# Kernel optimization log

Hardware: AMD Instinct MI355X
Metric: run time of the kernel (lower is better)

Reference implementation:

```python
import math
import jax, jax.numpy as jnp
from jax import lax

D_MODEL = 1024
BATCH = 8
SEQ = 2048
DEPTH = 1
DEC_BATCH = 128
DEC_SEQ = 1

D_LRU = D_MODEL // 2
D_S5 = D_MODEL - D_LRU
D_MIX = D_LRU + D_S5
LRU_HEADS = 8
LRU_HEAD_DIM = D_LRU // LRU_HEADS
CONV_W = 4
LRU_C = 8.0
S5_GROUP = 16
S5_GROUPS = D_S5 // S5_GROUP
S5_STATE = 64
D_FF = int(math.ceil(8 * D_MODEL / 3 / 256)) * 256
EPS = 1e-6
DT_MIN = 1e-3
DT_MAX = 1e-1


F32 = jnp.float32


def rmsnorm(x, g):
    x32 = x.astype(F32)
    y = x32 * lax.rsqrt(jnp.mean(x32 * x32, axis=-1, keepdims=True) + EPS)
    return y * g.astype(F32)


def _real_combine(l, r):
    a_l, b_l = l
    a_r, b_r = r
    return a_l * a_r, a_r * b_l + b_r


def linear_scan(a, b, h0):
    a_cum, h = lax.associative_scan(_real_combine, (a, b), axis=1)
    return h + a_cum * h0[:, None]


def _complex_combine(l, r):
    ar_l, ai_l, br_l, bi_l = l
    ar_r, ai_r, br_r, bi_r = r
    ar = ar_l * ar_r - ai_l * ai_r
    ai = ar_l * ai_r + ai_l * ar_r
    br = ar_r * br_l - ai_r * bi_l + br_r
    bi = ar_r * bi_l + ai_r * br_l + bi_r
    return ar, ai, br, bi


def complex_linear_scan(ar, ai, br, bi, h0r, h0i):
    cr, ci, hr, hi = lax.associative_scan(_complex_combine, (ar, ai, br, bi), axis=1)
    h0r_ = h0r[:, None]
    h0i_ = h0i[:, None]
    return hr + cr * h0r_ - ci * h0i_, hi + cr * h0i_ + ci * h0r_


def rg_lru(xc, h0, wa, ba, wx, bx, lam):
    B, T, _ = xc.shape
    xh = xc.reshape(B, T, LRU_HEADS, LRU_HEAD_DIM)
    r = jax.nn.sigmoid(jnp.einsum('bthi,hij->bthj', xh, wa.astype(F32)).reshape(B, T, D_LRU) + ba.astype(F32))
    i = jax.nn.sigmoid(jnp.einsum('bthi,hij->bthj', xh, wx.astype(F32)).reshape(B, T, D_LRU) + bx.astype(F32))
    log_a = LRU_C * r * jax.nn.log_sigmoid(lam.astype(F32))
    a = jnp.exp(log_a)
    mult = jnp.sqrt(-jnp.expm1(2.0 * log_a))
    hs = linear_scan(a, mult * (i * xc), h0.astype(F32))
    return hs, hs[:, -1]


def s5_layer(u, h0r, h0i, lam_re, lam_im, log_dt, b_re, b_im, c_re, c_im, d, w_glu):
    B, T, _ = u.shape
    ug = u.reshape(B, T, S5_GROUPS, S5_GROUP)
    lr = lam_re.astype(F32)
    li = lam_im.astype(F32)
    dt = jnp.exp(log_dt.astype(F32))[:, None]
    mag = jnp.exp(lr * dt)
    ab_r = mag * jnp.cos(li * dt)
    ab_i = mag * jnp.sin(li * dt)
    den = lr * lr + li * li
    fr = ((ab_r - 1.0) * lr + ab_i * li) / den
    fi = (ab_i * lr - (ab_r - 1.0) * li) / den
    br32 = b_re.astype(F32)
    bi32 = b_im.astype(F32)
    bb_r = fr[..., None] * br32 - fi[..., None] * bi32
    bb_i = fr[..., None] * bi32 + fi[..., None] * br32
    bu_r = jnp.einsum('btgc,gnc->btgn', ug, bb_r)
    bu_i = jnp.einsum('btgc,gnc->btgn', ug, bb_i)
    ar = jnp.broadcast_to(ab_r, bu_r.shape)
    ai = jnp.broadcast_to(ab_i, bu_i.shape)
    hr, hi = complex_linear_scan(ar, ai, bu_r, bu_i, h0r.astype(F32), h0i.astype(F32))
    y = jnp.einsum('btgn,gcn->btgc', hr, c_re.astype(F32)) - jnp.einsum('btgn,gcn->btgc', hi, c_im.astype(F32))
    y = y.reshape(B, T, D_S5) + d.astype(F32) * u
    z = jax.nn.gelu(y) @ w_glu.astype(F32)
    za, zb = jnp.split(z, 2, axis=-1)
    return za * jax.nn.sigmoid(zb), hr[:, -1], hi[:, -1]


def decoder_layer(x, c, conv_buf, lru_h0, s5_h0r, s5_h0i, p):
    T = x.shape[1]
    mod = jax.nn.silu(c.astype(F32)) @ p['ada_w'].astype(F32) + p['ada_b'].astype(F32)
    sh1, sc1, g1, sh2, sc2, g2 = jnp.split(mod[:, None, :], 6, axis=-1)

    hn = rmsnorm(x, p['norm1_g']) * (1.0 + sc1) + sh1
    proj = hn @ p['w_in'].astype(F32)
    lru_x = proj[..., :D_LRU]
    lru_gate = proj[..., D_LRU:2 * D_LRU]
    s5_u = proj[..., 2 * D_LRU:]

    xc_full = jnp.concatenate([conv_buf.astype(F32), lru_x], axis=1)
    conv_w = p['conv_w'].astype(F32)
    conv = p['conv_b'].astype(F32) + sum(conv_w[k] * xc_full[:, k:k + T] for k in range(CONV_W))
    new_conv = xc_full[:, -(CONV_W - 1):]
    hs, lru_last = rg_lru(conv, lru_h0, p['lru_wa'], p['lru_ba'], p['lru_wx'], p['lru_bx'], p['lru_lambda'])
    lru_out = hs * jax.nn.gelu(lru_gate)

    s5_out, s5_r, s5_i = s5_layer(s5_u, s5_h0r, s5_h0i, p['s5_lambda_re'], p['s5_lambda_im'], p['s5_log_dt'],
                                  p['s5_b_re'], p['s5_b_im'], p['s5_c_re'], p['s5_c_im'], p['s5_d'], p['s5_w_glu'])

    merged = jnp.concatenate([rmsnorm(lru_out, p['g_lru_out']), rmsnorm(s5_out, p['g_s5_out'])], axis=-1)
    x32 = x.astype(F32) + g1 * (merged @ p['w_out'].astype(F32))

    hn2 = rmsnorm(x32, p['norm2_g']) * (1.0 + sc2) + sh2
    ffn = (jax.nn.silu(hn2 @ p['ffn_w_gate'].astype(F32)) * (hn2 @ p['ffn_w_up'].astype(F32))) @ p['ffn_w_down'].astype(F32)
    x32 = x32 + g2 * ffn
    return x32.astype(x.dtype), new_conv, lru_last, s5_r, s5_i


def setup_inputs(seed: int = 0) -> dict:
    key = jax.random.key(seed)
    ks = jax.random.split(key, 40)
    nrm = lambda k, shape, s: jax.random.normal(k, shape, F32) * s
    u = jax.random.uniform(ks[12], (DEPTH, D_LRU), F32, 0.9, 0.999)
    s = u ** (1.0 / LRU_C)
    lru_lambda = jnp.log(s) - jnp.log1p(-s)
    n_idx = jnp.arange(S5_STATE, dtype=F32)
    s5_lambda_re = -0.5 + nrm(ks[13], (DEPTH, S5_GROUPS, S5_STATE), 0.01)
    s5_lambda_im = math.pi * n_idx + nrm(ks[14], (DEPTH, S5_GROUPS, S5_STATE), 0.01)
    s5_log_dt = jax.random.uniform(ks[15], (DEPTH, S5_GROUPS), F32, math.log(DT_MIN), math.log(DT_MAX))
    return {
        'x_prompt': nrm(ks[0], (BATCH, SEQ, D_MODEL), 1.0),
        'x_sample': nrm(ks[1], (DEC_BATCH, DEC_SEQ, D_MODEL), 1.0),
        'state_conv': nrm(ks[2], (DEPTH, DEC_BATCH, CONV_W - 1, D_LRU), 1.0),
        'state_lru': nrm(ks[3], (DEPTH, DEC_BATCH, D_LRU), 0.5),
        'state_s5_re': nrm(ks[4], (DEPTH, DEC_BATCH, S5_GROUPS, S5_STATE), 0.5),
        'state_s5_im': nrm(ks[5], (DEPTH, DEC_BATCH, S5_GROUPS, S5_STATE), 0.5),
        'c_prompt': nrm(ks[6], (BATCH, D_MODEL), 1.0),
        'c_sample': nrm(ks[7], (DEC_BATCH, D_MODEL), 1.0),
        'ada_w': nrm(ks[8], (DEPTH, D_MODEL, 6 * D_MODEL), 0.5 * D_MODEL ** -0.5),
        'ada_b': nrm(ks[9], (DEPTH, 6 * D_MODEL), 0.01),
        'norm1_g': 1.0 + nrm(ks[10], (DEPTH, D_MODEL), 0.01),
        'w_in': nrm(ks[11], (DEPTH, D_MODEL, 2 * D_LRU + D_S5), D_MODEL ** -0.5),
        'conv_w': nrm(ks[16], (DEPTH, CONV_W, D_LRU), CONV_W ** -0.5),
        'conv_b': nrm(ks[17], (DEPTH, D_LRU), 0.01),
        'lru_wa': nrm(ks[18], (DEPTH, LRU_HEADS, LRU_HEAD_DIM, LRU_HEAD_DIM), LRU_HEAD_DIM ** -0.5),
        'lru_ba': nrm(ks[19], (DEPTH, D_LRU), 0.01),
        'lru_wx': nrm(ks[20], (DEPTH, LRU_HEADS, LRU_HEAD_DIM, LRU_HEAD_DIM), LRU_HEAD_DIM ** -0.5),
        'lru_bx': nrm(ks[21], (DEPTH, D_LRU), 0.01),
        'lru_lambda': lru_lambda,
        's5_lambda_re': s5_lambda_re,
        's5_lambda_im': s5_lambda_im,
        's5_log_dt': s5_log_dt,
        's5_b_re': nrm(ks[22], (DEPTH, S5_GROUPS, S5_STATE, S5_GROUP), (2 * S5_GROUP) ** -0.5),
        's5_b_im': nrm(ks[23], (DEPTH, S5_GROUPS, S5_STATE, S5_GROUP), (2 * S5_GROUP) ** -0.5),
        's5_c_re': nrm(ks[24], (DEPTH, S5_GROUPS, S5_GROUP, S5_STATE), (2 * S5_STATE) ** -0.5),
        's5_c_im': nrm(ks[25], (DEPTH, S5_GROUPS, S5_GROUP, S5_STATE), (2 * S5_STATE) ** -0.5),
        's5_d': nrm(ks[26], (DEPTH, D_S5), 1.0),
        's5_w_glu': nrm(ks[27], (DEPTH, D_S5, 2 * D_S5), D_S5 ** -0.5),
        'g_lru_out': 1.0 + nrm(ks[28], (DEPTH, D_LRU), 0.01),
        'g_s5_out': 1.0 + nrm(ks[29], (DEPTH, D_S5), 0.01),
        'w_out': nrm(ks[30], (DEPTH, D_MIX, D_MODEL), D_MIX ** -0.5),
        'norm2_g': 1.0 + nrm(ks[31], (DEPTH, D_MODEL), 0.01),
        'ffn_w_gate': nrm(ks[32], (DEPTH, D_MODEL, D_FF), D_MODEL ** -0.5),
        'ffn_w_up': nrm(ks[33], (DEPTH, D_MODEL, D_FF), D_MODEL ** -0.5),
        'ffn_w_down': nrm(ks[34], (DEPTH, D_FF, D_MODEL), D_FF ** -0.5),
        'final_norm_g': 1.0 + nrm(ks[35], (D_MODEL,), 0.01),
    }


def reference(x_prompt, x_sample, state_conv, state_lru, state_s5_re, state_s5_im, c_prompt, c_sample,
              ada_w, ada_b, norm1_g, w_in, conv_w, conv_b, lru_wa, lru_ba, lru_wx, lru_bx, lru_lambda,
              s5_lambda_re, s5_lambda_im, s5_log_dt, s5_b_re, s5_b_im, s5_c_re, s5_c_im, s5_d, s5_w_glu,
              g_lru_out, g_s5_out, w_out, norm2_g, ffn_w_gate, ffn_w_up, ffn_w_down, final_norm_g):
    bp = x_prompt.shape[0]
    yp = x_prompt
    ys = x_sample
    conv_p, lru_p, s5r_p, s5i_p = [], [], [], []
    conv_s, lru_s, s5r_s, s5i_s = [], [], [], []
    for l in range(DEPTH):
        p = dict(ada_w=ada_w[l], ada_b=ada_b[l], norm1_g=norm1_g[l], w_in=w_in[l], conv_w=conv_w[l],
                 conv_b=conv_b[l], lru_wa=lru_wa[l], lru_ba=lru_ba[l], lru_wx=lru_wx[l], lru_bx=lru_bx[l],
                 lru_lambda=lru_lambda[l], s5_lambda_re=s5_lambda_re[l], s5_lambda_im=s5_lambda_im[l],
                 s5_log_dt=s5_log_dt[l], s5_b_re=s5_b_re[l], s5_b_im=s5_b_im[l], s5_c_re=s5_c_re[l],
                 s5_c_im=s5_c_im[l], s5_d=s5_d[l], s5_w_glu=s5_w_glu[l], g_lru_out=g_lru_out[l],
                 g_s5_out=g_s5_out[l], w_out=w_out[l], norm2_g=norm2_g[l], ffn_w_gate=ffn_w_gate[l],
                 ffn_w_up=ffn_w_up[l], ffn_w_down=ffn_w_down[l])
        yp, cp, hp, rp, ip = decoder_layer(
            yp, c_prompt,
            jnp.zeros((bp, CONV_W - 1, D_LRU), F32), jnp.zeros((bp, D_LRU), F32),
            jnp.zeros((bp, S5_GROUPS, S5_STATE), F32), jnp.zeros((bp, S5_GROUPS, S5_STATE), F32), p)
        ys, cs, hs, rs, is_ = decoder_layer(
            ys, c_sample, state_conv[l], state_lru[l], state_s5_re[l], state_s5_im[l], p)
        conv_p.append(cp); lru_p.append(hp); s5r_p.append(rp); s5i_p.append(ip)
        conv_s.append(cs); lru_s.append(hs); s5r_s.append(rs); s5i_s.append(is_)
    y_prompt = rmsnorm(yp, final_norm_g).astype(x_prompt.dtype)
    y_sample = rmsnorm(ys, final_norm_g).astype(x_sample.dtype)
    conv_prompt = jnp.stack(conv_p, 0).astype(state_conv.dtype)
    lru_prompt = jnp.stack(lru_p, 0).astype(state_lru.dtype)
    s5_re_prompt = jnp.stack(s5r_p, 0).astype(state_s5_re.dtype)
    s5_im_prompt = jnp.stack(s5i_p, 0).astype(state_s5_im.dtype)
    conv_sample = jnp.stack(conv_s, 0).astype(state_conv.dtype)
    lru_sample = jnp.stack(lru_s, 0).astype(state_lru.dtype)
# ... rest of the reference not shown
```

## Files before the change

kernel.hip:

```cpp
#include <hip/hip_runtime.h>
#include <hip/hip_cooperative_groups.h>
#include <cstdio>
#include <cstdint>
namespace cg = cooperative_groups;
namespace pg8 {
#define PG8_LAS __attribute__((address_space(3)))
typedef unsigned short bf16_t;
typedef short bf16x8 __attribute__((ext_vector_type(8)));
typedef float f32x4 __attribute__((ext_vector_type(4)));
typedef unsigned u32x4 __attribute__((ext_vector_type(4)));
constexpr int BM = 256, BK = 64, HALF = 128, HTB = HALF * BK * 2  , STAGE_BYTES = 8 * HTB, NXCD = 8, WGM = 8;

__host__ __device__ __forceinline__ int lds_byte(int r, int c) { const int st = (r >> 4) * 2 + (c >> 5), rr = r & 15, cc = c & 31, ob = rr * 64 + cc * 2; return st * 1024 + (ob ^ (((ob >> 9) & 1) << 5)); }
__host__ __device__ __forceinline__ void stage_rc(int b, int& R, int& C) { const int st = b / 1024, sb = b % 1024, swz = sb ^ (((sb >> 9) & 1) << 5); R = (st >> 1) * 16 + swz / 64; C = (st & 1) * 32 + (swz % 64) / 2; }
__host__ __device__ __forceinline__ int perm32(int rho) { const int n = rho >> 4, i = rho & 15; return 8 * (i >> 2) + 4 * n + (i & 3); }

struct Unit { int pm, pn, kt0, nkt, kind, slice; };
struct Gemm { const bf16_t* A; const bf16_t* Bt; int M, N, K; };

struct StaticOrder {
    int nM, nN, nwg, G, c;
    __host__ __device__ __forceinline__ void init(int M, int N, int G_, int c_) { nM = M / BM; nN = N / BM; nwg = nM * nN; G = G_; c = c_; }
    __host__ __device__ __forceinline__ bool next(int i, Unit& u) const {
        const long L = (long)i * G + c; if (L >= nwg) return false;
// ... 48 lines not shown
    S.a_ready(cur);
    if constexpr (SP2) {
        PG8_STAGE(PG8_SB(0, 0), cB, voffB); PG8_STAGE(PG8_SB(0, 1), cB + hstep, voffB); PG8_STAGE(PG8_SA(0, 0), cA, voffA); PG8_STAGE(PG8_SA(0, 1), cA + hstep, voffA);
        if (wr == 1) PG8_BAR;
        PG8_WAIT_V(2); PG8_BAR;
        PG8_STAGE(PG8_SB(1, 0), cB + kstep, voffB); PG8_STAGE(PG8_SA(1, 0), cA + kstep, voffA); PG8_STAGE(PG8_SB(1, 1), cB + hstep + kstep, voffB);
        PG8_WAIT_V(6); PG8_BAR;
    } else {
        PG8_STAGE(PG8_SB(0, 0), cB, voffB); PG8_STAGE(PG8_SA(0, 0), cA, voffA); PG8_STAGE(PG8_SB(0, 1), cB + hstep, voffB); PG8_STAGE(PG8_SA(0, 1), cA + hstep, voffA);
        if (wr == 1) PG8_BAR;
        PG8_WAIT_V(4); PG8_BAR;
        PG8_STAGE(PG8_SB(1, 0), cB + kstep, voffB); PG8_STAGE(PG8_SA(1, 0), cA + kstep, voffA); PG8_STAGE(PG8_SB(1, 1), cB + hstep + kstep, voffB);
        PG8_WAIT_V(6); PG8_BAR;
    }
    for (;;) {
        const bool has_next = S.next(ui + 1, nxt);
        const char* nA = has_next ? (const char*)g.A + (size_t)nxt.pm * tstep + (size_t)nxt.kt0 * kstep : cA; const char* nB = has_next ? (const char*)g.Bt + (size_t)nxt.pn * tstep + (size_t)nxt.kt0 * kstep : cB;
        const int nt = cur.nkt;
        for (int t = 0; t < nt; t += 2) {
            const bool last = (t == nt - 2);
            const char* a1 = cA + (size_t)(t + 1) * kstep;
            const char* a2 = last ? nA : cA + (size_t)(t + 2) * kstep; const char* b2 = last ? nB : cB + (size_t)(t + 2) * kstep;
            const char* a3 = a2 + kstep; const char* b3 = b2 + kstep;
            if (last && has_next) S.a_ready(nxt);
            if constexpr (SP2) {
            PG8_LDB(B0, 0, 0); PG8_LDB(B1, 0, 1); PG8_SCHED; PG8_LDA(At, 0, 0); PG8_STAGE(PG8_SA(1, 1), a1 + hstep, voffA);
            PG8_WAIT_V(8); PG8_WAIT_L(0); PG8_BAR; PG8_MMA(0, 0, At, B0); PG8_MMA(0, 1, At, B1); PG8_BAR; PG8_SCHED;
            PG8_LDA(At, 0, 1); PG8_STAGE(PG8_SB(0, 0), b2, voffB); PG8_STAGE(PG8_SB(0, 1), b2 + hstep, voffB); PG8_STAGE(PG8_SA(0, 0), a2, voffA);
            PG8_WAIT_V(8); PG8_WAIT_L(0); PG8_BAR; PG8_MMA(1, 0, At, B0); PG8_MMA(1, 1, At, B1); PG8_BAR; PG8_SCHED;
            PG8_LDB(B0, 1, 0); PG8_LDB(B1, 1, 1); PG8_SCHED; PG8_LDA(At, 1, 0); PG8_STAGE(PG8_SA(0, 1), a2 + hstep, voffA);
            PG8_WAIT_V(8); PG8_WAIT_L(0); PG8_BAR; PG8_MMA(0, 0, At, B0); PG8_MMA(0, 1, At, B1); PG8_BAR; PG8_SCHED;
            PG8_LDA(At, 1, 1); PG8_STAGE(PG8_SB(1, 0), b3, voffB); PG8_STAGE(PG8_SB(1, 1), b3 + hstep, voffB); PG8_STAGE(PG8_SA(1, 0), a3, voffA);
            PG8_WAIT_V(8); PG8_WAIT_L(0); PG8_BAR; PG8_MMA(1, 0, At, B0); PG8_MMA(1, 1, At, B1); PG8_BAR; PG8_SCHED;
            } else {
            PG8_LDB(B0, 0, 0); PG8_SCHED; PG8_LDA(At, 0, 0); PG8_STAGE(PG8_SA(1, 1), a1 + hstep, voffA);
            PG8_WAIT_L(8); PG8_BAR; PG8_WAIT_L(0); PG8_MMA(0, 0, At, B0); PG8_BAR; PG8_SCHED;
            PG8_LDB(B1, 0, 1); PG8_STAGE(PG8_SB(0, 0), b2, voffB);
            PG8_BAR; PG8_WAIT_L(0); PG8_MMA(0, 1, At, B1); PG8_BAR;
            PG8_LDA(At, 0, 1); PG8_STAGE(PG8_SA(0, 0), a2, voffA);
            PG8_BAR; PG8_WAIT_L(0); PG8_MMA(1, 0, At, B0); PG8_BAR; PG8_SCHED;
            PG8_STAGE(PG8_SB(0, 1), b2 + hstep, voffB);
            PG8_WAIT_V(6); PG8_BAR; PG8_MMA(1, 1, At, B1); PG8_BAR;
            PG8_LDB(B0, 1, 0); PG8_SCHED; PG8_LDA(At, 1, 0); PG8_STAGE(PG8_SA(0, 1), a2 + hstep, voffA);
            PG8_WAIT_L(8); PG8_BAR; PG8_WAIT_L(0); PG8_MMA(0, 0, At, B0); PG8_BAR; PG8_SCHED;
            PG8_LDB(B1, 1, 1); PG8_STAGE(PG8_SB(1, 0), b3, voffB);
            PG8_BAR; PG8_WAIT_L(0); PG8_MMA(0, 1, At, B1); PG8_BAR;
            PG8_LDA(At, 1, 1); PG8_STAGE(PG8_SA(1, 0), a3, voffA);
            PG8_BAR; PG8_WAIT_L(0); PG8_MMA(1, 0, At, B0); PG8_BAR; PG8_SCHED;
            PG8_STAGE(PG8_SB(1, 1), b3 + hstep, voffB);
            PG8_WAIT_V(6); PG8_BAR; PG8_MMA(1, 1, At, B1); PG8_BAR;
            }
        }
        if constexpr (ALIGN_EPI) { if (wr == 0) PG8_BAR; }
        if constexpr (!Epi::AFTER_DRAIN) { E(acc, cur, wr, wc, fr, fq); S.done(cur); }
        if (!has_next) break;
#pragma unroll
        for (int a = 0; a < 2; ++a)
#pragma unroll
            for (int b = 0; b < 2; ++b)
#pragma unroll
                for (int m = 0; m < 4; ++m)
#pragma unroll
                    for (int n = 0; n < 2; ++n) acc[a][b][m][n] = (f32x4){0.f, 0.f, 0.f, 0.f};
        cur = nxt; cA = nA; cB = nB; ++ui;
        if constexpr (ALIGN_EPI) { if (wr == 1) PG8_BAR; }
    }
    PG8_WAIT_V(0);
    if constexpr (!ALIGN_EPI) { if (wr == 0) PG8_BAR; }
    PG8_BAR;
    if constexpr (Epi::AFTER_DRAIN) { E.fused(acc, cur, wr, wc, fr, fq, lds, wid, lane); S.done(cur); }
#undef PG8_SA
#undef PG8_SB
#undef PG8_STAGE
#undef PG8_LDA
#undef PG8_LDB
#undef PG8_MMA
#undef PG8_WAIT_V
#undef PG8_WAIT_L
#undef PG8_BAR
#undef PG8_SCHED
}
}

#define LAS __attribute__((address_space(3)))
typedef unsigned short bf16;
typedef float f32x4 __attribute__((ext_vector_type(4)));
typedef float f32x2 __attribute__((ext_vector_type(2)));
typedef short bf16x8 __attribute__((ext_vector_type(8)));
typedef unsigned u32x4 __attribute__((ext_vector_type(4)));
typedef unsigned u32x2 __attribute__((ext_vector_type(2)));

constexpr int DM = 1024, NBP = 8, SEQ = 2048, MPR = NBP * SEQ, NBS = 128, MTOK = MPR + NBS, MPAD = 16640;
constexpr int DL = 512, NPROJ = 1536, NMOD = 6144, NBT = NBP + NBS, DFF = 2816;
constexpr int LCH = 64, NCH = SEQ / LCH;
constexpr int SCH = 16;
constexpr int SL = 16, SNCH = SEQ / SL, SROWS = NBP * SNCH;
constexpr float EPS = 1e-6f;
constexpr int NPHASE = 13;

constexpr size_t O_Y = 0, O_CONVP = (size_t)MTOK * DM, O_LRUP = O_CONVP + 8 * 3 * 512, O_S5RP = O_LRUP + 8 * 512, O_S5IP = O_S5RP + 8 * 32 * 64,
                 O_CONVS = O_S5IP + 8 * 32 * 64, O_LRUS = O_CONVS + 128 * 3 * 512, O_S5RS = O_LRUS + 128 * 512, O_S5IS = O_S5RS + 128 * 32 * 64, O_END = O_S5IS + 128 * 32 * 64;

constexpr size_t HM = 1u << 19;
constexpr size_t WS_WIN = 2 * HM, WS_WGLU = 8 * HM, WS_WOUT = 10 * HM, WS_WGU = 14 * HM, WS_WDN = 36 * HM  , WS_MOD = 48 * HM  ,
                 WS_TF = 56 * HM  , WS_E = 68 * HM  , WS_TAB = 72 * HM, WS_AGG = 74 * HM  ,
                 WS_XN = 80 * HM  , WS_LRUX = 146 * HM  , WS_GATE = 211 * HM  ,
                 WS_S5U = 244 * HM  , WS_HLOC = 277 * HM  , WS_CUM = 342 * HM, WS_GY = 407 * HM  ,
                 WS_SK = 440 * HM  , WS_HIN = 472 * HM  , WS_HB = 244 * HM  , WS_PART = 488 * HM  , WS_END = 512 * HM;
constexpr size_t T_ABAR = 0, T_A16 = 4096, T_BBR = 8192, T_BBI = 8192 + 32768;

struct KArgs { const float* in[36]; float* out; unsigned char* ws; int lo, hi; };

struct Ctx {
    const float* const* in; float* out; unsigned char* ws;
    __device__ __forceinline__ const float* I(int i) const { return in[i]; }
    __device__ __forceinline__ bf16* WIN() const { return (bf16*)(ws + WS_WIN); }
    __device__ __forceinline__ bf16* WGLU() const { return (bf16*)(ws + WS_WGLU); }
    __device__ __forceinline__ bf16* WOUT() const { return (bf16*)(ws + WS_WOUT); }
    __device__ __forceinline__ bf16* WGU() const { return (bf16*)(ws + WS_WGU); }
    __device__ __forceinline__ bf16* WDN() const { return (bf16*)(ws + WS_WDN); }
    __device__ __forceinline__ float* MOD() const { return (float*)(ws + WS_MOD); }
    __device__ __forceinline__ bf16* TF() const { return (bf16*)(ws + WS_TF); }
    __device__ __forceinline__ bf16* EM() const { return (bf16*)(ws + WS_E); }
    __device__ __forceinline__ float* TAB() const { return (float*)(ws + WS_TAB); }
    __device__ __forceinline__ f32x2* AGG() const { return (f32x2*)(ws + WS_AGG); }
    __device__ __forceinline__ bf16* XN() const { return (bf16*)(ws + WS_XN); }
    __device__ __forceinline__ bf16* MERGED() const { return (bf16*)(ws + WS_XN); }
    __device__ __forceinline__ float* LRUX() const { return (float*)(ws + WS_LRUX); }
    __device__ __forceinline__ bf16* XN2() const { return (bf16*)(ws + WS_LRUX); }
    __device__ __forceinline__ bf16* GATE() const { return (bf16*)(ws + WS_GATE); }
    __device__ __forceinline__ bf16* S5U() const { return (bf16*)(ws + WS_S5U); }
    __device__ __forceinline__ float* HLOC() const { return (float*)(ws + WS_HLOC); }
    __device__ __forceinline__ float* S5OUT() const { return (float*)(ws + WS_HLOC); }
    __device__ __forceinline__ float* CUM() const { return (float*)(ws + WS_CUM); }
    __device__ __forceinline__ bf16* GY() const { return (bf16*)(ws + WS_GY); }
    __device__ __forceinline__ float* SK() const { return (float*)(ws + WS_SK); }
    __device__ __forceinline__ bf16* HIN() const { return (bf16*)(ws + WS_HIN); }
    __device__ __forceinline__ bf16* HB() const { return (bf16*)(ws + WS_HB); }
    __device__ __forceinline__ float* PART() const { return (float*)(ws + WS_PART); }
};

#define LDS_WAIT() asm volatile("s_waitcnt lgkmcnt(0)" ::: "memory")
__device__ __forceinline__ unsigned pk2(float lo, float hi) { return pg8::cvt_pk_bf16(lo, hi); }
__device__ __forceinline__ float bf2f(unsigned b) { return __uint_as_float(b << 16); }
__device__ __forceinline__ float bflo(unsigned w) { return __uint_as_float(w << 16); }
__device__ __forceinline__ float bfhi(unsigned w) { return __uint_as_float(w & 0xffff0000u); }
__device__ __forceinline__ float wave_sum(float v) {
#pragma unroll
    for (int o = 1; o < 64; o <<= 1) v += __shfl_xor(v, o);
    return v;
}
__device__ __forceinline__ float sigm(float v) { return __builtin_amdgcn_rcpf(1.f + __builtin_amdgcn_exp2f(-1.44269504089f * v)); }
__device__ __forceinline__ float gelu_tanh(float x) { const float u = (-1.5957691216f * 1.44269504089f) * (x + 0.044715f * x * x * x); return x * __builtin_amdgcn_rcpf(1.f + __builtin_amdgcn_exp2f(u)); }
__device__ __forceinline__ int mod_row(int row) { return row < MPR ? (row >> 11) : (NBP + row - MPR); }
__device__ __forceinline__ u32x4 pack8(f32x4 a, f32x4 b) { u32x4 w; w.x = pk2(a[0], a[1]); w.y = pk2(a[2], a[3]); w.z = pk2(b[0], b[1]); w.w = pk2(b[2], b[3]); return w; }

struct Sched2 {
    pg8::StaticOrder so; int nkt_full, n_extra, ex_nn, ex_nkt;
    __device__ __forceinline__ void init(int N, int K, int G, int c, int ex_nkt_) { so.init(MPR, N, G, c); nkt_full = K / 64; ex_nn = N / 256; ex_nkt = ex_nkt_; n_extra = ex_nn * (nkt_full / ex_nkt_); }
    __device__ __forceinline__ bool next(int i, pg8::Unit& u) const {
        const long L = (long)i * so.G + so.c;
// ... 34 lines not shown
    }
};
struct EpiGlu {
    static constexpr bool PERM = true, AFTER_DRAIN = false; float* o; float* part;
    __device__ __forceinline__ void operator()(const f32x4 (&acc)[2][2][4][2], const pg8::Unit& u, int wr, int wc, int fr, int fq) const {
        if (u.kind == 2) { store_partial(acc, u, wr, wc, fr, fq, part); return; }
        const int col = u.pn * 128 + wc * 32 + 8 * fq;
#pragma unroll
        for (int ai = 0; ai < 2; ++ai)
#pragma unroll
            for (int m = 0; m < 4; ++m) { const int row = u.pm * 256 + ai * 128 + wr * 64 + m * 16 + fr; if (row >= MTOK) continue;
#pragma unroll
                for (int n = 0; n < 2; ++n) { const f32x4 a = acc[ai][0][m][n], b = acc[ai][1][m][n]; f32x4 s;
#pragma unroll
                    for (int i = 0; i < 4; ++i) s[i] = a[i] * sigm(b[i]);
                    *(f32x4*)(o + (size_t)row * 512 + col + 4 * n) = s; } }
    }
};
template <int GOFF> struct EpiRes {
    static constexpr bool PERM = true, AFTER_DRAIN = false; const float* xp; const float* xs; const float* mod; float* out; float* part;
    __device__ __forceinline__ void operator()(const f32x4 (&acc)[2][2][4][2], const pg8::Unit& u, int wr, int wc, int fr, int fq) const {
        if (u.kind == 2) { store_partial(acc, u, wr, wc, fr, fq, part); return; }
        const int colt = u.pn * 256 + wc * 32 + 8 * fq;
#pragma unroll
        for (int ai = 0; ai < 2; ++ai)
#pragma unroll
            for (int m = 0; m < 4; ++m) { const int row = u.pm * 256 + ai * 128 + wr * 64 + m * 16 + fr; if (row >= MTOK) continue;
                const float* gp = mod + (size_t)mod_row(row) * NMOD + GOFF; float* op = out + (size_t)row * DM;
                const float* bp = xp ? (row < MPR ? xp + (size_t)row * DM : xs + (size_t)(row - MPR) * DM) : op;
#pragma unroll
                for (int bj = 0; bj < 2; ++bj)
#pragma unroll
                    for (int n = 0; n < 2; ++n) { const int c = colt + bj * 128 + 4 * n; const f32x4 x4 = *(const f32x4*)(bp + c), g4 = *(const f32x4*)(gp + c);
                        *(f32x4*)(op + c) = x4 + g4 * acc[ai][bj][m][n]; } }
    }
};
struct EpiSwiglu {
    static constexpr bool PERM = true, AFTER_DRAIN = false; bf16* h;
    __device__ __forceinline__ void operator()(const f32x4 (&acc)[2][2][4][2], const pg8::Unit& u, int wr, int wc, int fr, int fq) const {
        const int col = u.pn * 128 + wc * 32 + 8 * fq;
#pragma unroll
        for (int ai = 0; ai < 2; ++ai)
#pragma unroll
            for (int m = 0; m < 4; ++m) { const int row = u.pm * 256 + ai * 128 + wr * 64 + m * 16 + fr; if (row >= MTOK) continue;
                f32x4 s[2];
#pragma unroll
                for (int n = 0; n < 2; ++n) { const f32x4 a = acc[ai][0][m][n], b = acc[ai][1][m][n];
#pragma unroll
                    for (int i = 0; i < 4; ++i) s[n][i] = a[i] * sigm(a[i]) * b[i]; }
                *(u32x4*)(h + (size_t)row * DFF + col) = pack8(s[0], s[1]); }
    }
};

__device__ __forceinline__ void transpose_item(const float* W, int ldw, int k0, int n0, bf16* WT, int K, int drow0, LAS bf16* scr, int lane) {
    const int lr = lane >> 4, lc = lane & 15;
    f32x4 v[16];
#pragma unroll
    for (int i = 0; i < 16; ++i) v[i] = *(const f32x4*)(W + (size_t)(k0 + lr + 4 * i) * ldw + n0 + 4 * lc);
#pragma unroll
    for (int i = 0; i < 16; ++i) { u32x2 p; p.x = pk2(v[i].x, v[i].y); p.y = pk2(v[i].z, v[i].w); *(LAS u32x2*)(scr + (lr + 4 * i) * 68 + 4 * lc) = p; }
    LDS_WAIT();
    const int kc = lane & 7;
#pragma unroll
    for (int j = 0; j < 8; ++j) { const int n = (lane >> 3) + 8 * j; const LAS bf16* sp = scr + (8 * kc) * 68 + n;
        u32x4 o; o.x = (unsigned)sp[0] | ((unsigned)sp[68] << 16); o.y = (unsigned)sp[2 * 68] | ((unsigned)sp[3 * 68] << 16);
        o.z = (unsigned)sp[4 * 68] | ((unsigned)sp[5 * 68] << 16); o.w = (unsigned)sp[6 * 68] | ((unsigned)sp[7 * 68] << 16);
        *(u32x4*)(WT + (size_t)(drow0 + n) * K + k0 + 8 * kc) = o; }
    LDS_WAIT();
}
__device__ __forceinline__ void transpose_dispatch(const Ctx& cx, int it, LAS bf16* scr, int lane) {
    if (it < 384) { const int kb = it / 24, nb = it % 24; transpose_item(cx.I(11), NPROJ, 64 * kb, 64 * nb, cx.WIN(), DM, 64 * nb, scr, lane); return; } it -= 384;
    if (it < 128) { const int kb = it / 16, nb = it % 16, n0 = 64 * nb; const int dr = 256 * ((n0 & 511) >> 7) + 128 * (n0 >> 9) + (n0 & 127);
        transpose_item(cx.I(27), 1024, 64 * kb, n0, cx.WGLU(), 512, dr, scr, lane); return; } it -= 128;
    if (it < 256) { const int kb = it / 16, nb = it % 16; transpose_item(cx.I(30), DM, 64 * kb, 64 * nb, cx.WOUT(), DM, 64 * nb, scr, lane); return; } it -= 256;
    if (it < 704) { const int kb = it / 44, nb = it % 44, n0 = 64 * nb; transpose_item(cx.I(32), DFF, 64 * kb, n0, cx.WGU(), DM, 256 * (n0 >> 7) + (n0 & 127), scr, lane); return; } it -= 704;
    if (it < 704) { const int kb = it / 44, nb = it % 44, n0 = 64 * nb; transpose_item(cx.I(33), DFF, 64 * kb, n0, cx.WGU(), DM, 256 * (n0 >> 7) + 128 + (n0 & 127), scr, lane); return; } it -= 704;
    { const int kb = it / 16, nb = it % 16; transpose_item(cx.I(34), DM, 64 * kb, 64 * nb, cx.WDN(), DFF, 64 * nb, scr, lane); }
}
constexpr int N_TR_ITEMS = 384 + 128 + 256 + 704 + 704 + 704;

__device__ __forceinline__ void ada_block(const Ctx& cx, int item, LAS unsigned char* lds) {
    const int tid = threadIdx.x, w = __builtin_amdgcn_readfirstlane(tid >> 6), lane = tid & 63, fr = lane & 15, fq = lane >> 4, n0 = 32 * item;
    const float* W = cx.I(8); const float* cp = cx.I(6); const float* cs = cx.I(7);
    bf16x8 wf[4][2];
#pragma unroll
    for (int ks = 0; ks < 4; ++ks)
#pragma unroll
        for (int nt = 0; nt < 2; ++nt) { const float* src = W + (size_t)(128 * w + 32 * ks + 8 * fq) * NMOD + n0 + 16 * nt + fr;
            u32x4 o; o.x = pk2(src[0], src[NMOD]); o.y = pk2(src[2 * NMOD], src[3 * NMOD]); o.z = pk2(src[4 * NMOD], src[5 * NMOD]); o.w = pk2(src[6 * NMOD], src[7 * NMOD]); wf[ks][nt] = __builtin_bit_cast(bf16x8, o); }
    f32x4 acc[9][2];
#pragma unroll
    for (int i = 0; i < 9; ++i) { acc[i][0] = (f32x4){0.f, 0.f, 0.f, 0.f}; acc[i][1] = (f32x4){0.f, 0.f, 0.f, 0.f}; }
#pragma unroll
    for (int mt = 0; mt < 9; ++mt) { int row = 16 * mt + fr; row = row < NBT ? row : NBT - 1;
        const float* src = (row < NBP ? cp + (size_t)row * DM : cs + (size_t)(row - NBP) * DM) + 128 * w + 8 * fq;
#pragma unroll
        for (int ks = 0; ks < 4; ++ks) { f32x4 a0 = *(const f32x4*)(src + 32 * ks), a1 = *(const f32x4*)(src + 32 * ks + 4);
#pragma unroll
            for (int i = 0; i < 4; ++i) { a0[i] = a0[i] * sigm(a0[i]); a1[i] = a1[i] * sigm(a1[i]); }
            const bf16x8 af = __builtin_bit_cast(bf16x8, pack8(a0, a1));
            acc[mt][0] = __builtin_amdgcn_mfma_f32_16x16x32_bf16(wf[ks][0], af, acc[mt][0], 0, 0, 0);
            acc[mt][1] = __builtin_amdgcn_mfma_f32_16x16x32_bf16(wf[ks][1], af, acc[mt][1], 0, 0, 0); } }
    LAS f32x4* red = (LAS f32x4*)lds;
#pragma unroll
    for (int st = 4; st >= 1; st >>= 1) {
        if (w >= st && w < 2 * st) {
// ... 345 lines not shown
#ifndef PHMASK
#define PHMASK 0x1fff
#endif
#define IN(k) (((PHMASK >> (k)) & 1) && a.lo <= (k) && (k) < a.hi)
#define SEAM(k) do { if (IN(k) && IN((k) + 1)) xcd_barrier(xbar); } while (0)

    if (IN(0)) for (int rep_ = 0; rep_ < 1 + ((REPMASK >> 0) & 1); ++rep_) {
        if (bid < 32 || G < 64) { for (int g = bid; g < 32; g += G) s5_tables(cx, g, lds); }
        const int nb2 = G >= 64 ? G - 32 : G, b2 = G >= 64 ? bid - 32 : bid;
        if (b2 >= 0) {
            for (int it = b2; it < 192; it += nb2) ada_block(cx, it, lds);
            LAS bf16* scr = (LAS bf16*)(lds + wave * 16384);
            for (int it = (nb2 - 1 - b2) * 8 + wave; it < N_TR_ITEMS; it += nb2 * 8) transpose_dispatch(cx, it, scr, lane);
        }
    }
    SEAM(0);
    if (IN(1)) for (int rep_ = 0; rep_ < 1 + ((REPMASK >> 1) & 1); ++rep_) {
        for (int r = gw; r < MTOK; r += NGW) { const float* xr = r < MPR ? cx.I(0) + (size_t)r * DM : cx.I(1) + (size_t)(r - MPR) * DM; const float* md = cx.MOD() + (size_t)mod_row(r) * NMOD;
            norm_mod_row(xr, cx.I(10), md + 1024, md, cx.XN() + (size_t)r * DM, lane); }
    }
    SEAM(1);
    if (IN(2)) for (int rep_ = 0; rep_ < 1 + ((REPMASK >> 2) & 1); ++rep_) {
        pg8::Gemm g{cx.XN(), cx.WIN(), MPAD, NPROJ, DM}; Sched2 S; S.init(NPROJ, DM, G, bid, DM / 64);
        EpiProj E{cx.LRUX(), cx.GATE(), cx.S5U()};
        pg8::gemm_phase<EpiProj, Sched2, true, true>(lds, g, S, E);
    }
    SEAM(2);
    if (IN(3)) for (int rep_ = 0; rep_ < 1 + ((REPMASK >> 3) & 1); ++rep_) {
#ifndef NO_LRU
        for (int q_ = 0; q_ < 1 + ((REPMASK >> 13) & 1); ++q_)
        for (int u = bid; u < 256 + NBS / SCH; u += G) {
            if (u < 256) lru_local_unit(cx, u * LCH, LCH, false, u, lds); else lru_local_unit(cx, MPR + (u - 256) * SCH, SCH, true, 0, lds);
        }
#endif
#ifndef NO_E
        for (int q_ = 0; q_ < 1 + ((REPMASK >> 14) & 1); ++q_)
        for (int it = gw; it < 2048; it += NGW) s5_gemm_e_item(cx, it, lane);
#endif
    }
    SEAM(3);
    if (IN(4)) for (int rep_ = 0; rep_ < 1 + ((REPMASK >> 4) & 1); ++rep_) {
        if (wave == 0) { for (int it = bid; it < 256; it += G) s5_chain_item(cx, it, lane); }
        for (int u = bid; u < 256 + NBS / SCH; u += G) {
            if (u < 256) lru_fix_unit(cx, u * LCH, LCH, false, u >> 5, u & 31, lds); else lru_fix_unit(cx, MPR + (u - 256) * SCH, SCH, true, 0, 0, lds);
        }
    }
    SEAM(4);
    if (IN(5)) for (int rep_ = 0; rep_ < 1 + ((REPMASK >> 5) & 1); ++rep_) {
        for (int it = gw; it < 2048; it += NGW) s5_gemm_tf_item(cx, it, lane);
        for (int it = gw; it < NBS * 32; it += NGW) s5_sample_item(cx, it, lane);
    }
    SEAM(5);
    if (IN(6)) for (int rep_ = 0; rep_ < 1 + ((REPMASK >> 6) & 1); ++rep_) {
        pg8::Gemm g{cx.GY(), cx.WGLU(), MPAD, 1024, 512}; Sched2 S; S.init(1024, 512, G, bid, 2);
        EpiGlu E{cx.S5OUT(), cx.PART()};
        pg8::gemm_phase<EpiGlu, Sched2, true, true>(lds, g, S, E);
    }
    SEAM(6);
    if (IN(7)) for (int rep_ = 0; rep_ < 1 + ((REPMASK >> 7) & 1); ++rep_) {
        const float* gs = cx.I(29);
        for (int r = gw; r < MTOK; r += NGW) { const float* sr = cx.S5OUT() + (size_t)r * 512;
            f32x4 v0, v1;
            if (r < MPR) { v0 = ((const f32x4*)sr)[lane]; v1 = ((const f32x4*)sr)[lane + 64]; }
            else { const float* pp = cx.PART() + (size_t)(r - MPR) * 1024; const int c0 = 4 * lane, ca0 = 256 * (c0 >> 7) + (c0 & 127), ca1 = ca0 + 512;
                f32x4 a0 = (f32x4){0.f, 0.f, 0.f, 0.f}, b0 = a0, a1 = a0, b1 = a0;
#pragma unroll
                for (int sl = 0; sl < 4; ++sl) { const float* q = pp + (size_t)sl * 128 * 1024; a0 += *(const f32x4*)(q + ca0); b0 += *(const f32x4*)(q + ca0 + 128); a1 += *(const f32x4*)(q + ca1); b1 += *(const f32x4*)(q + ca1 + 128); }
#pragma unroll
                for (int i = 0; i < 4; ++i) { v0[i] = a0[i] * sigm(b0[i]); v1[i] = a1[i] * sigm(b1[i]); } }
            const float ss = (v0.x * v0.x + v0.y * v0.y) + (v0.z * v0.z + v0.w * v0.w) + (v1.x * v1.x + v1.y * v1.y) + (v1.z * v1.z + v1.w * v1.w);
            const float rstd = rsqrtf(wave_sum(ss) * (1.f / 512) + EPS);
            const f32x4 o0 = v0 * rstd * ((const f32x4*)gs)[lane], o1 = v1 * rstd * ((const f32x4*)gs)[lane + 64];
            bf16* mp = cx.MERGED() + (size_t)r * DM + 512; u32x2 w0, w1; w0.x = pk2(o0.x, o0.y); w0.y = pk2(o0.z, o0.w); w1.x = pk2(o1.x, o1.y); w1.y = pk2(o1.z, o1.w);
            *(u32x2*)(mp + 4 * lane) = w0; *(u32x2*)(mp + 256 + 4 * lane) = w1; }
    }
    SEAM(7);
    if (IN(8)) for (int rep_ = 0; rep_ < 1 + ((REPMASK >> 8) & 1); ++rep_) {
        pg8::Gemm g{cx.MERGED(), cx.WOUT(), MPAD, DM, DM}; Sched2 S; S.init(DM, DM, G, bid, 2);
        EpiRes<2048> E{cx.I(0), cx.I(1), cx.MOD(), cx.out, cx.PART()};
        pg8::gemm_phase<EpiRes<2048>, Sched2, true, true>(lds, g, S, E);
    }
    SEAM(8);
    if (IN(9)) for (int rep_ = 0; rep_ < 1 + ((REPMASK >> 9) & 1); ++rep_) {
        for (int r = gw; r < MTOK; r += NGW) { const float* md = cx.MOD() + (size_t)mod_row(r) * NMOD;
            if (r >= MPR) { const float* pp = cx.PART() + (size_t)(r - MPR) * 1024; const float* xr = cx.I(1) + (size_t)(r - MPR) * DM; float* orow = cx.out + (size_t)r * DM;
#pragma unroll
                for (int j = 0; j < 4; ++j) { const int col = 4 * (lane + 64 * j); f32x4 sm = (f32x4){0.f, 0.f, 0.f, 0.f};
#pragma unroll
                    for (int sl = 0; sl < 8; ++sl) sm += *(const f32x4*)(pp + (size_t)sl * 128 * 1024 + col);
                    *(f32x4*)(orow + col) = *(const f32x4*)(xr + col) + *(const f32x4*)(md + 2048 + col) * sm; } }
            norm_mod_row(cx.out + (size_t)r * DM, cx.I(31), md + 4096, md + 3072, cx.XN2() + (size_t)r * DM, lane); }
    }
    SEAM(9);
    if (IN(10)) for (int rep_ = 0; rep_ < 1 + ((REPMASK >> 10) & 1); ++rep_) {
        pg8::Gemm g{cx.XN2(), cx.WGU(), MPAD, 2 * DFF, DM}; Sched2 S; S.init(2 * DFF, DM, G, bid, DM / 64);
        EpiSwiglu E{cx.HB()};
        pg8::gemm_phase<EpiSwiglu, Sched2, true, true>(lds, g, S, E);
    }
    SEAM(10);
    if (IN(11)) for (int rep_ = 0; rep_ < 1 + ((REPMASK >> 11) & 1); ++rep_) {
        pg8::Gemm g{cx.HB(), cx.WDN(), MPAD, DM, DFF}; Sched2 S; S.init(DM, DFF, G, bid, 2);
        EpiRes<5120> E{nullptr, nullptr, cx.MOD(), cx.out, cx.PART()};
        pg8::gemm_phase<EpiRes<5120>, Sched2, true, true>(lds, g, S, E);
    }
    SEAM(11);
    if (IN(12)) for (int rep_ = 0; rep_ < 1 + ((REPMASK >> 12) & 1); ++rep_) {
        const float* fg = cx.I(35);
        for (int r = gw; r < MTOK; r += NGW) { float* xr = cx.out + (size_t)r * DM; f32x4 v[4]; float ss = 0.f;
#pragma unroll
            for (int j = 0; j < 4; ++j) { v[j] = ((const f32x4*)xr)[lane + 64 * j];
                if (r >= MPR) { const int col = 4 * (lane + 64 * j); const float* pp = cx.PART() + (size_t)(r - MPR) * 1024 + col; f32x4 sm = (f32x4){0.f, 0.f, 0.f, 0.f};
#pragma unroll 2
                    for (int sl = 0; sl < 22; ++sl) sm += *(const f32x4*)(pp + (size_t)sl * 128 * 1024);
                    v[j] += *(const f32x4*)(cx.MOD() + (size_t)mod_row(r) * NMOD + 5120 + col) * sm; }
                ss += (v[j].x * v[j].x + v[j].y * v[j].y) + (v[j].z * v[j].z + v[j].w * v[j].w); }
            const float rstd = rsqrtf(wave_sum(ss) * (1.f / DM) + EPS);
#pragma unroll
            for (int j = 0; j < 4; ++j) ((f32x4*)xr)[lane + 64 * j] = v[j] * rstd * ((const f32x4*)fg)[lane + 64 * j]; }
    }
#undef IN
#undef SEAM
}

constexpr int LDS_BYTES = 131072 + 256;
#ifndef MK_SINGLE
#define MK_SINGLE 1
#endif
extern "C" void kernel_launch(void* const* d_in, const int* in_sizes, int n_in, void* d_out, int out_size, void* d_ws, size_t ws_size, hipStream_t stream) {
    static int grid = 0;
    if (grid == 0) {
        if (n_in != 36 || (size_t)out_size != O_END || ws_size < WS_END) { fprintf(stderr, "kernel_launch: unexpected shapes n_in %d out %d ws %zu\n", n_in, out_size, ws_size); grid = -1; return; }
        int dev = 0, cus = 0, per_cu = 0;
        hipGetDevice(&dev); hipDeviceGetAttribute(&cus, hipDeviceAttributeMultiprocessorCount, dev);
        hipFuncSetAttribute((const void*)fwd_kernel, hipFuncAttributeMaxDynamicSharedMemorySize, LDS_BYTES);
        hipOccupancyMaxActiveBlocksPerMultiprocessor(&per_cu, (const void*)fwd_kernel, 512, LDS_BYTES);
        if (per_cu < 1) { fprintf(stderr, "kernel_launch: occupancy query says %d blocks per CU\n", per_cu); grid = -1; return; }
        grid = cus;
    }
    if (grid < 0) return;
    if (hipMemsetAsync(d_ws, 0, 65536, stream) != hipSuccess) { fprintf(stderr, "kernel_launch: memset of the barrier words failed\n"); return; }
    KArgs a{};
    for (int i = 0; i < 36; ++i) a.in[i] = (const float*)d_in[i];
    a.out = (float*)d_out; a.ws = (unsigned char*)d_ws;
#if MK_SINGLE
    a.lo = 0; a.hi = NPHASE;
    void* args[] = {&a};
    hipError_t e = hipLaunchCooperativeKernel((const void*)fwd_kernel, dim3(grid), dim3(512), args, LDS_BYTES, stream);
    if (e != hipSuccess) fprintf(stderr, "cooperative launch failed: %s (grid %d)\n", hipGetErrorString(e), grid);
#else
    for (int p = 0; p < NPHASE; ++p) { a.lo = p; a.hi = p + 1; hipLaunchKernelGGL(fwd_kernel, dim3(grid), dim3(512), LDS_BYTES, stream, a); }
#endif
}
```

Baseline: 798.1 us.

## Fuse row RMSNorm into GEMM epilogues via cross-workgroup row-sum exchange

The GLU, output-projection and down-projection GEMM phases now compute the following RMSNorm (and the adaLN modulation) inside their epilogues for prompt rows. Tiles that share a row band exchange partial sums of squares through global slots and an atomic counter spin-wait. A new static schedule gives each workgroup exactly one 256x256 unit plus optional split-K decode slices. The separate normalisation phases now handle only the decode rows. This removes full-tensor reloads and rewrites of the activations, but it requires exactly 256 CUs and adds an inter-workgroup spin barrier per tile.

```diff
diff --git a/kernel.hip b/kernel.hip
--- a/kernel.hip
+++ b/kernel.hip
@@ -124,7 +124,7 @@
             }
         }
         if constexpr (ALIGN_EPI) { if (wr == 0) PG8_BAR; }
-        if constexpr (!Epi::AFTER_DRAIN) { E(acc, cur, wr, wc, fr, fq); S.done(cur); }
+        if constexpr (!Epi::AFTER_DRAIN) { E(acc, cur, wr, wc, fr, fq); S.done(cur); } else { if (has_next) E(acc, cur, wr, wc, fr, fq); }
         if (!has_next) break;
 #pragma unroll
         for (int a = 0; a < 2; ++a)
@@ -179,6 +179,7 @@
                  WS_XN = 80 * HM  , WS_LRUX = 146 * HM  , WS_GATE = 211 * HM  ,
                  WS_S5U = 244 * HM  , WS_HLOC = 277 * HM  , WS_CUM = 342 * HM, WS_GY = 407 * HM  ,
                  WS_SK = 440 * HM  , WS_HIN = 472 * HM  , WS_HB = 244 * HM  , WS_PART = 488 * HM  , WS_END = 512 * HM;
+constexpr size_t WS_XSLOT = 65536;
 constexpr size_t T_ABAR = 0, T_A16 = 4096, T_BBR = 8192, T_BBI = 8192 + 32768;
 
 struct KArgs { const float* in[36]; float* out; unsigned char* ws; int lo, hi; };
@@ -319,6 +320,109 @@
     }
 };
 
+struct Sched3 {
+    pg8::StaticOrder so; int nkt_full, n_extra, ex_nn, ex_nkt;
+    __device__ __forceinline__ void init(int N, int K, int G, int c, int ex_nkt_) { so.init(MPR, N, G, c); nkt_full = K / 64; ex_nn = N / 256; ex_nkt = ex_nkt_; n_extra = ex_nn * (nkt_full / ex_nkt_); }
+    __device__ __forceinline__ bool next(int i, pg8::Unit& u) const {
+        const bool has_ex = so.c < n_extra; const int j = has_ex ? i : i + 1;
+        if (j > 1) return false;
+        const bool prompt = (j == 1); const int e = so.c;
+        pg8::Unit t; t.pm = 0; t.pn = 0; t.kt0 = 0; t.nkt = 0; t.kind = 0; t.slice = 0;
+        if (prompt) so.next(0, t);
+        const int sl = prompt ? 0 : e / ex_nn;
+        pg8::Unit r; r.pm = prompt ? t.pm : 64; r.pn = prompt ? t.pn : e % ex_nn; r.kt0 = sl * ex_nkt; r.nkt = prompt ? nkt_full : ex_nkt; r.kind = prompt ? 0 : 2; r.slice = sl;
+        u = r; return true;
+    }
+    __device__ __forceinline__ void a_ready(const pg8::Unit&) const {}
+    __device__ __forceinline__ void done(const pg8::Unit&) const {}
+};
+struct RmsPanel {
+    float* xbuf;
+    unsigned* cnt;
+    float inv_n, eps;
+    __device__ __forceinline__ void put(float t, int r, int wc, int fq, LAS unsigned char* lds) const { t += __shfl_xor(t, 16); t += __shfl_xor(t, 32); if (fq == 0) ((LAS float*)lds)[r * 4 + wc] = t; }
+    __device__ __forceinline__ void finish(const pg8::Unit& u, LAS unsigned char* lds, int wid, int lane) const {
+        LAS float* P = (LAS float*)lds; LAS float* S = (LAS float*)(lds + 4096);
+        asm volatile("s_waitcnt lgkmcnt(0)" ::: "memory"); __builtin_amdgcn_s_barrier(); asm volatile("" ::: "memory");
+        const int row = wid * 32 + (lane & 31);
+        if (lane < 32) { const f32x4 p = *(const LAS f32x4*)(P + row * 4); const float t = (p.x + p.y) + (p.z + p.w);
+            __hip_atomic_store(xbuf + ((size_t)(u.pm * 256 + row) * 4 + u.pn), t, __ATOMIC_RELAXED, __HIP_MEMORY_SCOPE_AGENT); }
+        asm volatile("s_waitcnt vmcnt(0)" ::: "memory");
+        if (lane == 0) __hip_atomic_fetch_add(cnt + 64 * u.pm, 1u, __ATOMIC_RELAXED, __HIP_MEMORY_SCOPE_AGENT);
+        if (wid == 0) { unsigned sp = 0;
+            while ((unsigned)__builtin_amdgcn_readfirstlane(__hip_atomic_load(cnt + 64 * u.pm, __ATOMIC_RELAXED, __HIP_MEMORY_SCOPE_AGENT)) < 32u) { __builtin_amdgcn_s_sleep(2); if (++sp > (1u << 22)) break; }
+            __builtin_amdgcn_fence(__ATOMIC_ACQUIRE, "agent"); }
+        asm volatile("s_waitcnt vmcnt(0) lgkmcnt(0)" ::: "memory"); __builtin_amdgcn_s_barrier(); asm volatile("" ::: "memory");
+        if (lane < 32) { const float* slot = xbuf + (size_t)(u.pm * 256 + row) * 4; float t = 0.f;
+#pragma unroll
+            for (int q = 0; q < 4; ++q) t += __hip_atomic_load(slot + q, __ATOMIC_RELAXED, __HIP_MEMORY_SCOPE_AGENT);
+            S[row] = rsqrtf(t * inv_n + eps); }
+        asm volatile("s_waitcnt lgkmcnt(0)" ::: "memory"); __builtin_amdgcn_s_barrier(); asm volatile("" ::: "memory");
+    }
+};
+struct EpiGluNorm {
+    static constexpr bool PERM = true, AFTER_DRAIN = true; bf16* merged; const float* gs; float* part; RmsPanel st;
+    __device__ __forceinline__ void operator()(const f32x4 (&acc)[2][2][4][2], const pg8::Unit& u, int wr, int wc, int fr, int fq) const { if (u.kind == 2) store_partial(acc, u, wr, wc, fr, fq, part); }
+    __device__ __forceinline__ void fused(f32x4 (&acc)[2][2][4][2], const pg8::Unit& u, int wr, int wc, int fr, int fq, LAS unsigned char* lds, int wid, int lane) const {
+#pragma unroll
+        for (int ai = 0; ai < 2; ++ai)
+#pragma unroll
+            for (int m = 0; m < 4; ++m) { float ss = 0.f;
+#pragma unroll
+                for (int n = 0; n < 2; ++n) { const f32x4 a = acc[ai][0][m][n], b = acc[ai][1][m][n]; f32x4 sv;
+#pragma unroll
+                    for (int i = 0; i < 4; ++i) { sv[i] = a[i] * sigm(b[i]); ss += sv[i] * sv[i]; }
+                    acc[ai][0][m][n] = sv; }
+                st.put(ss, ai * 128 + wr * 64 + m * 16 + fr, wc, fq, lds); }
+        st.finish(u, lds, wid, lane);
+        const LAS float* S = (const LAS float*)(lds + 4096);
+        const int col = u.pn * 128 + wc * 32 + 8 * fq; const f32x4 g0 = *(const f32x4*)(gs + col), g1 = *(const f32x4*)(gs + col + 4);
+#pragma unroll
+        for (int ai = 0; ai < 2; ++ai)
+#pragma unroll
+            for (int m = 0; m < 4; ++m) { const int r = ai * 128 + wr * 64 + m * 16 + fr; const float rstd = S[r];
+                *(u32x4*)(merged + (size_t)(u.pm * 256 + r) * DM + 512 + col) = pack8(acc[ai][0][m][0] * rstd * g0, acc[ai][0][m][1] * rstd * g1); }
+    }
+};
+template <int MODE> struct EpiResNorm {
+    static constexpr bool PERM = true, AFTER_DRAIN = true; const float* xp; const float* mod; const float* gn; float* out; bf16* xn; float* part; RmsPanel st;
+    __device__ __forceinline__ void operator()(const f32x4 (&acc)[2][2][4][2], const pg8::Unit& u, int wr, int wc, int fr, int fq) const { if (u.kind == 2) store_partial(acc, u, wr, wc, fr, fq, part); }
+    __device__ __forceinline__ void fused(f32x4 (&acc)[2][2][4][2], const pg8::Unit& u, int wr, int wc, int fr, int fq, LAS unsigned char* lds, int wid, int lane) const {
+        const int colt = u.pn * 256 + wc * 32 + 8 * fq; const float* mrow = mod + (size_t)(u.pm >> 3) * NMOD;
+        constexpr int GOFF = MODE == 1 ? 2048 : 5120;
+        f32x4 gv[2][2];
+#pragma unroll
+        for (int bj = 0; bj < 2; ++bj)
+#pragma unroll
+            for (int n = 0; n < 2; ++n) gv[bj][n] = *(const f32x4*)(mrow + GOFF + colt + bj * 128 + 4 * n);
+#pragma unroll
+        for (int ai = 0; ai < 2; ++ai)
+#pragma unroll
+            for (int m = 0; m < 4; ++m) { const size_t ro = (size_t)(u.pm * 256 + ai * 128 + wr * 64 + m * 16 + fr) * DM + colt; const float* bp = (MODE == 1 ? xp : out) + ro; float ss = 0.f;
+#pragma unroll
+                for (int bj = 0; bj < 2; ++bj)
+#pragma unroll
+                    for (int n = 0; n < 2; ++n) { const f32x4 v = *(const f32x4*)(bp + bj * 128 + 4 * n) + gv[bj][n] * acc[ai][bj][m][n]; acc[ai][bj][m][n] = v;
+                        if (MODE == 1) *(f32x4*)(out + ro + bj * 128 + 4 * n) = v;
+                        ss += (v.x * v.x + v.y * v.y) + (v.z * v.z + v.w * v.w); }
+                st.put(ss, ai * 128 + wr * 64 + m * 16 + fr, wc, fq, lds);
+                asm volatile("" : "+v"(acc[ai][0][m][0]), "+v"(acc[ai][0][m][1]), "+v"(acc[ai][1][m][0]), "+v"(acc[ai][1][m][1]));
+                asm volatile("" ::: "memory"); }
+        st.finish(u, lds, wid, lane);
+        const LAS float* S = (const LAS float*)(lds + 4096);
+#pragma unroll
+        for (int bj = 0; bj < 2; ++bj) { const int c = colt + bj * 128;
+            f32x4 w0 = *(const f32x4*)(gn + c), w1 = *(const f32x4*)(gn + c + 4), s0 = (f32x4){0.f, 0.f, 0.f, 0.f}, s1 = s0;
+            if (MODE == 1) { w0 = w0 * (1.f + *(const f32x4*)(mrow + 4096 + c)); w1 = w1 * (1.f + *(const f32x4*)(mrow + 4096 + c + 4)); s0 = *(const f32x4*)(mrow + 3072 + c); s1 = *(const f32x4*)(mrow + 3072 + c + 4); }
+#pragma unroll
+            for (int ai = 0; ai < 2; ++ai)
+#pragma unroll
+                for (int m = 0; m < 4; ++m) { const int r = ai * 128 + wr * 64 + m * 16 + fr; const float rstd = S[r]; const size_t ro = (size_t)(u.pm * 256 + r) * DM + c;
+                    const f32x4 o0 = acc[ai][bj][m][0] * rstd * w0 + s0, o1 = acc[ai][bj][m][1] * rstd * w1 + s1;
+                    if (MODE == 1) *(u32x4*)(xn + ro) = pack8(o0, o1); else { *(f32x4*)(out + ro) = o0; *(f32x4*)(out + ro + 4) = o1; } } }
+    }
+};
+
 __device__ __forceinline__ void transpose_item(const float* W, int ldw, int k0, int n0, bf16* WT, int K, int drow0, LAS bf16* scr, int lane) {
     const int lr = lane >> 4, lc = lane & 15;
     f32x4 v[16];
@@ -770,14 +874,14 @@
     }
     SEAM(5);
     if (IN(6)) for (int rep_ = 0; rep_ < 1 + ((REPMASK >> 6) & 1); ++rep_) {
-        pg8::Gemm g{cx.GY(), cx.WGLU(), MPAD, 1024, 512}; Sched2 S; S.init(1024, 512, G, bid, 2);
-        EpiGlu E{cx.S5OUT(), cx.PART()};
-        pg8::gemm_phase<EpiGlu, Sched2, true, true>(lds, g, S, E);
+        pg8::Gemm g{cx.GY(), cx.WGLU(), MPAD, 1024, 512}; Sched3 S; S.init(1024, 512, G, bid, 2);
+        EpiGluNorm E{cx.MERGED(), cx.I(29), cx.PART(), RmsPanel{(float*)(cx.ws + WS_XSLOT), (unsigned*)cx.ws + 4096, 1.f / 512, EPS}};
+        pg8::gemm_phase<EpiGluNorm, Sched3, true, true>(lds, g, S, E);
     }
     SEAM(6);
     if (IN(7)) for (int rep_ = 0; rep_ < 1 + ((REPMASK >> 7) & 1); ++rep_) {
         const float* gs = cx.I(29);
-        for (int r = gw; r < MTOK; r += NGW) { const float* sr = cx.S5OUT() + (size_t)r * 512;
+        for (int r = MPR + gw; r < MTOK; r += NGW) { const float* sr = cx.S5OUT() + (size_t)r * 512;
             f32x4 v0, v1;
             if (r < MPR) { v0 = ((const f32x4*)sr)[lane]; v1 = ((const f32x4*)sr)[lane + 64]; }
             else { const float* pp = cx.PART() + (size_t)(r - MPR) * 1024; const int c0 = 4 * lane, ca0 = 256 * (c0 >> 7) + (c0 & 127), ca1 = ca0 + 512;
@@ -794,13 +898,13 @@
     }
     SEAM(7);
     if (IN(8)) for (int rep_ = 0; rep_ < 1 + ((REPMASK >> 8) & 1); ++rep_) {
-        pg8::Gemm g{cx.MERGED(), cx.WOUT(), MPAD, DM, DM}; Sched2 S; S.init(DM, DM, G, bid, 2);
-        EpiRes<2048> E{cx.I(0), cx.I(1), cx.MOD(), cx.out, cx.PART()};
-        pg8::gemm_phase<EpiRes<2048>, Sched2, true, true>(lds, g, S, E);
+        pg8::Gemm g{cx.MERGED(), cx.WOUT(), MPAD, DM, DM}; Sched3 S; S.init(DM, DM, G, bid, 2);
+        EpiResNorm<1> E{cx.I(0), cx.MOD(), cx.I(31), cx.out, cx.XN2(), cx.PART(), RmsPanel{(float*)(cx.ws + WS_XSLOT + 262144), (unsigned*)cx.ws + 8192, 1.f / DM, EPS}};
+        pg8::gemm_phase<EpiResNorm<1>, Sched3, true, true>(lds, g, S, E);
     }
     SEAM(8);
     if (IN(9)) for (int rep_ = 0; rep_ < 1 + ((REPMASK >> 9) & 1); ++rep_) {
-        for (int r = gw; r < MTOK; r += NGW) { const float* md = cx.MOD() + (size_t)mod_row(r) * NMOD;
+        for (int r = MPR + gw; r < MTOK; r += NGW) { const float* md = cx.MOD() + (size_t)mod_row(r) * NMOD;
             if (r >= MPR) { const float* pp = cx.PART() + (size_t)(r - MPR) * 1024; const float* xr = cx.I(1) + (size_t)(r - MPR) * DM; float* orow = cx.out + (size_t)r * DM;
 #pragma unroll
                 for (int j = 0; j < 4; ++j) { const int col = 4 * (lane + 64 * j); f32x4 sm = (f32x4){0.f, 0.f, 0.f, 0.f};
@@ -817,14 +921,14 @@
     }
     SEAM(10);
     if (IN(11)) for (int rep_ = 0; rep_ < 1 + ((REPMASK >> 11) & 1); ++rep_) {
-        pg8::Gemm g{cx.HB(), cx.WDN(), MPAD, DM, DFF}; Sched2 S; S.init(DM, DFF, G, bid, 2);
-        EpiRes<5120> E{nullptr, nullptr, cx.MOD(), cx.out, cx.PART()};
-        pg8::gemm_phase<EpiRes<5120>, Sched2, true, true>(lds, g, S, E);
+        pg8::Gemm g{cx.HB(), cx.WDN(), MPAD, DM, DFF}; Sched3 S; S.init(DM, DFF, G, bid, 2);
+        EpiResNorm<2> E{nullptr, cx.MOD(), cx.I(35), cx.out, nullptr, cx.PART(), RmsPanel{(float*)(cx.ws + WS_XSLOT + 524288), (unsigned*)cx.ws + 12288, 1.f / DM, EPS}};
+        pg8::gemm_phase<EpiResNorm<2>, Sched3, true, true>(lds, g, S, E);
     }
     SEAM(11);
     if (IN(12)) for (int rep_ = 0; rep_ < 1 + ((REPMASK >> 12) & 1); ++rep_) {
         const float* fg = cx.I(35);
-        for (int r = gw; r < MTOK; r += NGW) { float* xr = cx.out + (size_t)r * DM; f32x4 v[4]; float ss = 0.f;
+        for (int r = MPR + gw; r < MTOK; r += NGW) { float* xr = cx.out + (size_t)r * DM; f32x4 v[4]; float ss = 0.f;
 #pragma unroll
             for (int j = 0; j < 4; ++j) { v[j] = ((const f32x4*)xr)[lane + 64 * j];
                 if (r >= MPR) { const int col = 4 * (lane + 64 * j); const float* pp = cx.PART() + (size_t)(r - MPR) * 1024 + col; f32x4 sm = (f32x4){0.f, 0.f, 0.f, 0.f};
@@ -853,6 +957,7 @@
         hipFuncSetAttribute((const void*)fwd_kernel, hipFuncAttributeMaxDynamicSharedMemorySize, LDS_BYTES);
         hipOccupancyMaxActiveBlocksPerMultiprocessor(&per_cu, (const void*)fwd_kernel, 512, LDS_BYTES);
         if (per_cu < 1) { fprintf(stderr, "kernel_launch: occupancy query says %d blocks per CU\n", per_cu); grid = -1; return; }
+        if (cus != 256) { fprintf(stderr, "kernel_launch: built for 256 CUs (one 256x256 unit per workgroup in the fused-norm GEMM phases), found %d\n", cus); grid = -1; return; }
         grid = cus;
     }
     if (grid < 0) return;
```

Measured after the change: 756.6 us. 1.05x faster.
